# Optimization experiments

Hardware: AMD Instinct MI355X
Metric: run time of the kernel (lower is better)

## Reference

```python
"""Interleaved hybrid decoder trunk, DEPTH = 4 layers with pattern [A, B, C, A].

Layer i uses token mixer (i mod 3) alone:
  A: sliding-window (128) grouped-query softmax attention with per-head learned
     attention sinks and ALiBi distance penalties, evaluated in banded 128-blocks.
  B: stick-breaking attention (no softmax, no positional encoding, strictly
     causal), swept over 128-query blocks, log-space cumulative sums.
  C: RetNet multi-scale retention in chunkwise-recurrent form (chunk 128),
     per-head RMS normalisation and swish output gate.
Every mixer is followed by a dense squared-ReLU MLP (hidden 4*D_MODEL).
Pre-RMSNorm before each sub-layer, plain residual adds, final RMSNorm.

Input  x: (BATCH, SEQ, D_MODEL) float32
Output  : (BATCH, SEQ, D_MODEL)
"""
import jax, jax.numpy as jnp
from jax import lax

D_MODEL = 1024
BATCH = 4
SEQ = 4096
DEPTH = 4

N_MIXERS = 3
RMS_EPS = 1e-6
BLOCK = 128
NEG = -1e30

SWA_HEAD_DIM = 64
SWA_HEADS = D_MODEL // SWA_HEAD_DIM
SWA_KV_HEADS = SWA_HEADS // 8
SWA_GROUP = SWA_HEADS // SWA_KV_HEADS
WINDOW = 128

SB_HEAD_DIM = 64
SB_HEADS = D_MODEL // SB_HEAD_DIM

RET_QK_DIM = 256
RET_HEADS = D_MODEL // RET_QK_DIM
RET_V_DIM = 2 * RET_QK_DIM

D_FF = 4 * D_MODEL

N_A = len(range(0, DEPTH, N_MIXERS))
N_B = len(range(1, DEPTH, N_MIXERS))
N_C = len(range(2, DEPTH, N_MIXERS))


def rms_norm(x, g):
    xf = x.astype(jnp.float32)
    y = xf * lax.rsqrt(jnp.mean(xf * xf, axis=-1, keepdims=True) + RMS_EPS)
    return (y * g.astype(jnp.float32)).astype(x.dtype)


def alibi_slopes(n_heads):
    return jnp.exp2(-8.0 * jnp.arange(1, n_heads + 1, dtype=jnp.float32) / n_heads)


def swa_mixer(h, w_qkv, sinks, w_o):
    """Sliding-window GQA with attention sinks and ALiBi, banded blocks."""
    B_, T, _ = h.shape
    nb = T // BLOCK
    HD, KV, G = SWA_HEAD_DIM, SWA_KV_HEADS, SWA_GROUP
    qkv = h @ w_qkv
    q, k, v = jnp.split(qkv, [SWA_HEADS * HD, (SWA_HEADS + KV) * HD], axis=-1)
    q = q.reshape(B_, nb, BLOCK, KV, G, HD)
    k = k.reshape(B_, nb, BLOCK, KV, HD)
    v = v.reshape(B_, nb, BLOCK, KV, HD)

    def with_prev(a):
        prev = jnp.pad(a, ((0, 0), (1, 0), (0, 0), (0, 0), (0, 0)))[:, :-1]
        return jnp.concatenate([prev, a], axis=2)

    kb, vb = with_prev(k), with_prev(v)
    s = jnp.einsum('bnqkgd,bnskd->bnkgqs', q, kb).astype(jnp.float32) * (HD ** -0.5)

    blk = jnp.arange(nb)[:, None, None]
    qi = jnp.arange(BLOCK)[None, :, None]
    kj = jnp.arange(2 * BLOCK)[None, None, :]
    dist = BLOCK + qi - kj
    kpos = (blk - 1) * BLOCK + kj
    mask = (dist >= 0) & (dist < WINDOW) & (kpos >= 0)
    slopes = alibi_slopes(SWA_HEADS).reshape(1, 1, KV, G, 1, 1)
    bias = -slopes * dist.astype(jnp.float32)[None, :, None, None]
    logits = jnp.where(mask[None, :, None, None], s + bias, NEG)

    sink = sinks.astype(jnp.float32).reshape(1, 1, KV, G, 1, 1)
    m = jnp.maximum(jnp.max(logits, axis=-1, keepdims=True), sink)
    p = jnp.exp(logits - m)
    probs = p / (jnp.sum(p, axis=-1, keepdims=True) + jnp.exp(sink - m))
    o = jnp.einsum('bnkgqs,bnskd->bnqkgd', probs.astype(vb.dtype), vb)
    return o.reshape(B_, T, SWA_HEADS * HD) @ w_o


def stick_breaking_mixer(h, w_qkv, w_o):
    """Stick-breaking attention: A[t,s] = sigmoid(z_ts) * prod_{s<j<t} (1 - sigmoid(z_tj)), s < t."""
    B_, T, _ = h.shape
    HD, H = SB_HEAD_DIM, SB_HEADS
    qkv = (h @ w_qkv).reshape(B_, T, 3, H, HD)
    q = jnp.transpose(qkv[:, :, 0], (0, 2, 1, 3))
    k = jnp.transpose(qkv[:, :, 1], (0, 2, 1, 3))
    v = jnp.transpose(qkv[:, :, 2], (0, 2, 1, 3))
    scale = HD ** -0.5
    outs = []
    for n in range(T // BLOCK):
        q0, end = n * BLOCK, (n + 1) * BLOCK
        z = jnp.einsum('bhqd,bhsd->bhqs', q[:, :, q0:end], k[:, :, :end]).astype(jnp.float32) * scale
        t_pos = q0 + jnp.arange(BLOCK)[:, None]
        s_pos = jnp.arange(end)[None, :]
        causal = (s_pos < t_pos)[None, None]
        log_beta = jax.nn.log_sigmoid(z)
        log_1m_beta = jnp.where(causal, jax.nn.log_sigmoid(-z), 0.0)
        rest = lax.cumsum(log_1m_beta, axis=3, reverse=True) - log_1m_beta
        a = jnp.where(causal, jnp.exp(log_beta + rest), 0.0)
        outs.append(jnp.einsum('bhqs,bhsd->bhqd', a.astype(v.dtype), v[:, :, :end]))
    o = jnp.concatenate(outs, axis=2)
    return jnp.transpose(o, (0, 2, 1, 3)).reshape(B_, T, H * HD) @ w_o


def retention_mixer(h, w_in, w_o):
    """RetNet multi-scale retention, chunkwise-recurrent form, swish gate."""
    B_, T, _ = h.shape
    nc, C, H, dk, dv = T // BLOCK, BLOCK, RET_HEADS, RET_QK_DIM, RET_V_DIM
    proj = h @ w_in
    q, k, v, g = jnp.split(proj, [H * dk, 2 * H * dk, 2 * H * dk + H * dv], axis=-1)
    q = q.astype(jnp.float32).reshape(B_, nc, C, H, dk)
    k = k.astype(jnp.float32).reshape(B_, nc, C, H, dk) * (dk ** -0.5)
    v = v.astype(jnp.float32).reshape(B_, nc, C, H, dv)

    log_gamma = jnp.log1p(-jnp.exp2(-5.0 - jnp.arange(H, dtype=jnp.float32)))
    idx = jnp.arange(C)
    diff = idx[:, None] - idx[None, :]
    decay_mat = jnp.where(diff >= 0,
                          jnp.exp(log_gamma[:, None, None] * jnp.maximum(diff, 0).astype(jnp.float32)),
                          0.0)
    scores = jnp.einsum('bnihd,bnjhd->bnhij', q, k) * decay_mat
    o_inner = jnp.einsum('bnhij,bnjhe->bnihe', scores, v)
    q_decay = jnp.exp(log_gamma[:, None] * (idx + 1).astype(jnp.float32))
    k_decay = jnp.exp(log_gamma[:, None] * (C - 1 - idx).astype(jnp.float32))
    chunk_decay = jnp.exp(log_gamma * C)[None, :, None, None]
    kv_chunk = jnp.einsum('bnjhd,hj,bnjhe->bnhde', k, k_decay, v)

    def step(state, kv_n):
        return state * chunk_decay + kv_n, state

    init = jnp.zeros((B_, H, dk, dv), jnp.float32)
    _, prev_states = lax.scan(step, init, jnp.moveaxis(kv_chunk, 1, 0))
    prev_states = jnp.moveaxis(prev_states, 0, 1)
    o_cross = jnp.einsum('bnihd,hi,bnhde->bnihe', q, q_decay, prev_states)
    o = o_inner + o_cross
    o = o * lax.rsqrt(jnp.mean(o * o, axis=-1, keepdims=True) + RMS_EPS)
    o = o.reshape(B_, T, H * dv)
    y = jax.nn.silu(g.astype(jnp.float32)) * o
    return y.astype(h.dtype) @ w_o


def squared_relu_mlp(h, w_up, w_down):
    a = jax.nn.relu(h @ w_up)
    return (a * a) @ w_down


def setup_inputs(seed: int = 0) -> dict:
    key = jax.random.key(seed)
    ks = jax.random.split(key, 16)

    def dense(k, shape):
        return jax.random.normal(k, shape, jnp.float32) * (shape[-2] ** -0.5)

    def gain(k, shape):
        return 1.0 + 0.02 * jax.random.normal(k, shape, jnp.float32)

    swa_qkv_dim = (SWA_HEADS + 2 * SWA_KV_HEADS) * SWA_HEAD_DIM
    ret_in_dim = 2 * RET_HEADS * RET_QK_DIM + 2 * RET_HEADS * RET_V_DIM
    return {
        "x": jax.random.normal(ks[0], (BATCH, SEQ, D_MODEL), jnp.float32),
        "attn_norm": gain(ks[1], (DEPTH, D_MODEL)),
        "mlp_norm": gain(ks[2], (DEPTH, D_MODEL)),
        "final_norm": gain(ks[3], (D_MODEL,)),
        "swa_w_qkv": dense(ks[4], (N_A, D_MODEL, swa_qkv_dim)),
        "swa_sinks": 0.5 * jax.random.normal(ks[5], (N_A, SWA_HEADS), jnp.float32),
        "swa_w_o": dense(ks[6], (N_A, SWA_HEADS * SWA_HEAD_DIM, D_MODEL)),
        "sb_w_qkv": dense(ks[7], (N_B, D_MODEL, 3 * SB_HEADS * SB_HEAD_DIM)),
        "sb_w_o": dense(ks[8], (N_B, SB_HEADS * SB_HEAD_DIM, D_MODEL)),
        "ret_w_in": dense(ks[9], (N_C, D_MODEL, ret_in_dim)),
        "ret_w_o": dense(ks[10], (N_C, RET_HEADS * RET_V_DIM, D_MODEL)),
        "mlp_w_up": dense(ks[11], (DEPTH, D_MODEL, D_FF)),
        "mlp_w_down": dense(ks[12], (DEPTH, D_FF, D_MODEL)),
    }


def reference(x, attn_norm, mlp_norm, final_norm, swa_w_qkv, swa_sinks, swa_w_o,
              sb_w_qkv, sb_w_o, ret_w_in, ret_w_o, mlp_w_up, mlp_w_down):
    h = x
    for i in range(DEPTH):
        kind, j = i % N_MIXERS, i // N_MIXERS
        u = rms_norm(h, attn_norm[i])
        if kind == 0:
            mix = swa_mixer(u, swa_w_qkv[j], swa_sinks[j], swa_w_o[j])
        elif kind == 1:
            mix = stick_breaking_mixer(u, sb_w_qkv[j], sb_w_o[j])
        else:
            mix = retention_mixer(u, ret_w_in[j], ret_w_o[j])
        h = h + mix
        h = h + squared_relu_mlp(rms_norm(h, mlp_norm[i]), mlp_w_up[i], mlp_w_down[i])
    return rms_norm(h, final_norm)
```

## Files before the change

### kernel.hip

```cpp
#include <hip/hip_runtime.h>
#include <hip/hip_cooperative_groups.h>
#include <cstdio>
#include <cstdint>
namespace cg = cooperative_groups;
namespace pg8 {
#define PG8_LAS __attribute__((address_space(3)))
typedef unsigned short bf16_t;
typedef short bf16x8 __attribute__((ext_vector_type(8)));
typedef float f32x4 __attribute__((ext_vector_type(4)));
typedef unsigned u32x4 __attribute__((ext_vector_type(4)));
constexpr int BM = 256, BK = 64, HALF = 128, HTB = HALF * BK * 2  , STAGE_BYTES = 8 * HTB, NXCD = 8, WGM = 8;

__host__ __device__ __forceinline__ int lds_byte(int r, int c) { const int st = (r >> 4) * 2 + (c >> 5), rr = r & 15, cc = c & 31, ob = rr * 64 + cc * 2; return st * 1024 + (ob ^ (((ob >> 9) & 1) << 5)); }
__host__ __device__ __forceinline__ void stage_rc(int b, int& R, int& C) { const int st = b / 1024, sb = b % 1024, swz = sb ^ (((sb >> 9) & 1) << 5); R = (st >> 1) * 16 + swz / 64; C = (st & 1) * 32 + (swz % 64) / 2; }
__host__ __device__ __forceinline__ int perm32(int rho) { const int n = rho >> 4, i = rho & 15; return 8 * (i >> 2) + 4 * n + (i & 3); }

struct Unit { int pm, pn; };
struct Gemm { const bf16_t* A; const bf16_t* Bt; int M, N, K; };

struct StaticOrder {
    int nM, nN, nwg, G, c;
    __host__ __device__ void init(int M, int N, int G_, int c_) { nM = M / BM; nN = N / BM; nwg = nM * nN; G = G_; c = c_; }
    __host__ __device__ bool next(int i, Unit& u) const {
        const long L = (long)i * G + c; if (L >= nwg) return false;
// ... 381 lines not shown
#pragma unroll
        for (int d = 0; d < 64; ++d) acc[d] = 0.f;
        float carry = 0.f;
        for (int s = t - 1; s >= 0; --s) {
            const bf16* kp = qkv + (size_t)(m - (t - s)) * 3072 + 1024 + head * 64; const bf16* vp = kp + 1024;
            float z = 0.f;
#pragma unroll
            for (int c = 0; c < 8; ++c) { const u32x4 w = ((const u32x4*)kp)[c]; float k8[8]; UNPACK8(k8, w);
#pragma unroll
                for (int e = 0; e < 8; ++e) z += q[8 * c + e] * k8[e]; }
            const float sp = fmaxf(z, 0.f) + __logf(1.f + __expf(-fabsf(z)));
            const float p = __expf(z - sp + carry);
            carry -= sp;
#pragma unroll
            for (int c = 0; c < 8; ++c) { const u32x4 w = ((const u32x4*)vp)[c]; float v8[8]; UNPACK8(v8, w);
#pragma unroll
                for (int e = 0; e < 8; ++e) acc[8 * c + e] += p * v8[e]; }
        }
        u32x4* op = (u32x4*)(o + (size_t)m * 1024 + head * 64);
#pragma unroll
        for (int c = 0; c < 8; ++c) { u32x4 w; w.x = cvt_pk_bf16(acc[8 * c], acc[8 * c + 1]); w.y = cvt_pk_bf16(acc[8 * c + 2], acc[8 * c + 3]);
            w.z = cvt_pk_bf16(acc[8 * c + 4], acc[8 * c + 5]); w.w = cvt_pk_bf16(acc[8 * c + 6], acc[8 * c + 7]); op[c] = w; }
    }
}
__device__ __forceinline__ void ret_naive(const bf16* qk, bf16* vo, int gtid, int gthreads) {
    for (int idx = gtid; idx < 16 * 512 * 16; idx += gthreads) {
        const int dqi = idx & 15, e = (idx >> 4) & 511, bh = idx >> 13, b = bh >> 2, h = bh & 3;
        const float gamma = 1.f - exp2f(-5.f - (float)h);
        float S[16];
#pragma unroll
        for (int j = 0; j < 16; ++j) S[j] = 0.f;
        for (int t = 0; t < SEQ; ++t) {
            const size_t row = (size_t)b * SEQ + t;
            const u32x4* qp = (const u32x4*)(qk + row * 2048 + h * 256 + dqi * 16);
            const u32x4* kp = (const u32x4*)(qk + row * 2048 + 1024 + h * 256 + dqi * 16);
            bf16* vp = vo + row * 2048 + h * 512 + e;
            const float v = __uint_as_float((unsigned)(*vp) << 16);
            float q16[16], k16[16];
            { const u32x4 w0 = qp[0], w1 = qp[1]; UNPACK8(q16, w0); UNPACK8(q16 + 8, w1); }
            { const u32x4 w0 = kp[0], w1 = kp[1]; UNPACK8(k16, w0); UNPACK8(k16 + 8, w1); }
            float part = 0.f;
#pragma unroll
            for (int j = 0; j < 16; ++j) { S[j] = gamma * S[j] + k16[j] * v; part += q16[j] * S[j]; }
            part += __shfl_xor(part, 1); part += __shfl_xor(part, 2); part += __shfl_xor(part, 4); part += __shfl_xor(part, 8);
            if (dqi == 0) *vp = (bf16)(cvt_pk_bf16(part, 0.f) & 0xffffu);
        }
    }
}

typedef short bf16x8 __attribute__((ext_vector_type(8)));
typedef short s16x4 __attribute__((ext_vector_type(4)));
typedef float f32x16 __attribute__((ext_vector_type(16)));
#define MFMA32(a, b, c) __builtin_amdgcn_mfma_f32_32x32x16_bf16((a), (b), (c), 0, 0, 0)
__device__ __forceinline__ s16x4 tr16(const LAS unsigned char* p) { return __builtin_bit_cast(s16x4, __builtin_amdgcn_ds_read_tr16_b64_v4i16((LAS s16x4*)p)); }
__device__ __forceinline__ bf16x8 pack8(const float* a) {
    u32x4 w; w.x = cvt_pk_bf16(a[0], a[1]); w.y = cvt_pk_bf16(a[2], a[3]); w.z = cvt_pk_bf16(a[4], a[5]); w.w = cvt_pk_bf16(a[6], a[7]);
    return __builtin_bit_cast(bf16x8, w);
}
constexpr int SB_ROW = 144, SB_TILE = 64 * SB_ROW;
__device__ __forceinline__ void sb_phase(const bf16* qkv, bf16* o, LAS unsigned char* lds, int vcu, int G, int tid) {
    const int lane = tid & 63, wave = __builtin_amdgcn_readfirstlane(tid >> 6), r32 = lane & 31, hi = lane >> 5;
    const int srow = tid >> 3, sch = tid & 7;
    const int i16 = lane & 15, tq = i16 >> 2, tp = i16 & 3, blk = (lane >> 4) & 1;
    const int vtr_off = (4 * hi + tq) * SB_ROW + (16 * blk + 4 * tp) * 2;
    LAS unsigned* flg = (LAS unsigned*)(lds + 4 * SB_TILE);
    for (int P = vcu; P < 512; P += G) {
        const int bh = P >> 3, jj = P & 7, b = bh >> 4, h = bh & 15;
        for (int half = 0; half < 2; ++half) {
            const int jq = half ? 15 - jj : jj;
            const size_t mb = (size_t)b * SEQ;
            const bf16* kbase = qkv + mb * 3072 + 1024 + h * 64; const bf16* vbase = kbase + 1024;
            const int tq0 = 256 * jq + 32 * wave;
            bf16x8 qf[4];
            { const bf16* qp = qkv + (mb + tq0 + r32) * 3072 + h * 64 + 8 * hi;
#pragma unroll
              for (int d0 = 0; d0 < 4; ++d0) qf[d0] = *(const bf16x8*)(qp + 16 * d0); }
            f32x16 o0, o1;
#pragma unroll
            for (int r = 0; r < 16; ++r) { o0[r] = 0.f; o1[r] = 0.f; }
            float carry = 0.f; bool mydone = false;
            const int nst = 4 * jq + 4;
            { const size_t roff = (size_t)(64 * (nst - 1) + srow) * 3072 + sch * 8;
              const u32x4 kk = *(const u32x4*)(kbase + roff), vv = *(const u32x4*)(vbase + roff);
              *(LAS u32x4*)(lds + srow * SB_ROW + sch * 16) = kk; *(LAS u32x4*)(lds + 2 * SB_TILE + srow * SB_ROW + sch * 16) = vv; }
            __syncthreads();
            for (int st = nst - 1, it = 0; st >= 0; --st, ++it) {
                const int cb = it & 1;
                const LAS unsigned char* Kb = lds + cb * SB_TILE; const LAS unsigned char* Vb = lds + 2 * SB_TILE + cb * SB_TILE;
                u32x4 kk, vv;
                if (st > 0) { const size_t roff = (size_t)(64 * (st - 1) + srow) * 3072 + sch * 8; kk = *(const u32x4*)(kbase + roff); vv = *(const u32x4*)(vbase + roff); }
                if (64 * st < tq0 + 32 && !mydone) {
                    const bool diag = (64 * st + 63 >= tq0);
#pragma unroll
                    for (int sub = 1; sub >= 0; --sub) {
                        f32x16 p;
#pragma unroll
                        for (int r = 0; r < 16; ++r) p[r] = 0.f;
                        const LAS unsigned char* kp = Kb + (32 * sub + r32) * SB_ROW + 16 * hi;
#pragma unroll
                        for (int d0 = 0; d0 < 4; ++d0) p = MFMA32(*(const LAS bf16x8*)(kp + 32 * d0), qf[d0], p);
                        float l[16]; const int sg0 = 64 * st + 32 * sub + 4 * hi, tg = tq0 + r32;
#pragma unroll
                        for (int r = 0; r < 16; ++r) {
                            const float z = p[r]; const float e = __builtin_amdgcn_exp2f(z); float lg = __builtin_amdgcn_logf(1.f + e); lg = z > 32.f ? z : lg;
                            const bool valid = !diag || (sg0 + (r & 3) + 8 * (r >> 2) < tg);
                            l[r] = valid ? -lg : 0.f;
                        }
                        float gs[4], ot[4], ps[4];
#pragma unroll
                        for (int g = 0; g < 4; ++g) { gs[g] = (l[4 * g] + l[4 * g + 1]) + (l[4 * g + 2] + l[4 * g + 3]); ot[g] = __shfl_xor(gs[g], 32); ps[g] = gs[g] + ot[g]; }
                        float T[4]; T[3] = 0.f; T[2] = ps[3]; T[1] = ps[3] + ps[2]; T[0] = T[1] + ps[1];
                        const float total = T[0] + ps[0];
                        float A[16];
#pragma unroll
                        for (int g = 0; g < 4; ++g) {
                            const float base = carry + T[g] + (hi == 0 ? ot[g] : 0.f);
                            const float i3 = base + l[4 * g + 3], i2 = i3 + l[4 * g + 2], i1 = i2 + l[4 * g + 1], i0 = i1 + l[4 * g];
                            A[4 * g + 3] = __builtin_amdgcn_exp2f(p[4 * g + 3] + i3); A[4 * g + 2] = __builtin_amdgcn_exp2f(p[4 * g + 2] + i2);
                            A[4 * g + 1] = __builtin_amdgcn_exp2f(p[4 * g + 1] + i1); A[4 * g] = __builtin_amdgcn_exp2f(p[4 * g] + i0);
                        }
                        if (diag) {
#pragma unroll
                            for (int r = 0; r < 16; ++r) A[r] = (sg0 + (r & 3) + 8 * (r >> 2) < tg) ? A[r] : 0.f;
                        }
                        carry += total;
                        const bf16x8 pf0 = pack8(A), pf1 = pack8(A + 8);
#pragma unroll
                        for (int s = 0; s < 2; ++s) {
                            const LAS unsigned char* vp = Vb + (32 * sub + 16 * s) * SB_ROW + vtr_off;
                            const s16x4 a0 = tr16(vp), a1 = tr16(vp + 8 * SB_ROW), b0 = tr16(vp + 64), b1 = tr16(vp + 64 + 8 * SB_ROW);
                            const bf16x8 vf0 = __builtin_shufflevector(a0, a1, 0, 1, 2, 3, 4, 5, 6, 7), vf1 = __builtin_shufflevector(b0, b1, 0, 1, 2, 3, 4, 5, 6, 7);
                            o0 = MFMA32(vf0, s ? pf1 : pf0, o0); o1 = MFMA32(vf1, s ? pf1 : pf0, o1);
                        }
                    }
                }
                if (64 * st < tq0 + 32) mydone = __all(carry <= -150.f);
                if (lane == 0) flg[(it & 1) * 8 + wave] = mydone ? 1u : 0u;
                if (st > 0) { LAS unsigned char* Kn = lds + (cb ^ 1) * SB_TILE; *(LAS u32x4*)(Kn + srow * SB_ROW + sch * 16) = kk; *(LAS u32x4*)(Kn + 2 * SB_TILE + srow * SB_ROW + sch * 16) = vv; }
                __syncthreads();
                { const u32x4 f0 = *(const LAS u32x4*)(flg + (it & 1) * 8), f1 = *(const LAS u32x4*)(flg + (it & 1) * 8 + 4);
                  if ((f0.x & f0.y & f0.z & f0.w & f1.x & f1.y & f1.z & f1.w) != 0u) break; }
            }
            bf16* op = o + (mb + tq0 + r32) * 1024 + h * 64 + 4 * hi;
#pragma unroll
            for (int g = 0; g < 4; ++g) {
                u32x2 w0, w1; w0.x = cvt_pk_bf16(o0[4 * g], o0[4 * g + 1]); w0.y = cvt_pk_bf16(o0[4 * g + 2], o0[4 * g + 3]);
                w1.x = cvt_pk_bf16(o1[4 * g], o1[4 * g + 1]); w1.y = cvt_pk_bf16(o1[4 * g + 2], o1[4 * g + 3]);
                *(u32x2*)(op + 8 * g) = w0; *(u32x2*)(op + 32 + 8 * g) = w1;
            }
        }
    }
}

__device__ __forceinline__ void swa_phase(const bf16* qkv, const float* sinks, bf16* o, LAS unsigned char* lds, int vcu, int G, int tid) {
    const int lane = tid & 63, wave = __builtin_amdgcn_readfirstlane(tid >> 6), r32 = lane & 31, hi = lane >> 5;
    const int i16 = lane & 15, tq = i16 >> 2, tp = i16 & 3, blk = (lane >> 4) & 1;
    const int vtr_off = (4 * hi + tq) * SB_ROW + (16 * blk + 4 * tp) * 2;
    LAS unsigned char* Kb = lds; LAS unsigned char* Vb = lds + 256 * SB_ROW;
    for (int u = vcu; u < 256; u += G) {
        const int kv = u & 1, n = (u >> 1) & 31, b = u >> 6;
        const int head = kv * 8 + wave;
        const float slope = exp2f(-0.5f * (float)(head + 1)), sink = sinks[head];
        __syncthreads();
#pragma unroll
        for (int c4 = 0; c4 < 4; ++c4) {
            const int idx = tid + NTHREADS * c4, kr = idx >> 3, ch = idx & 7;
            u32x4 kk = (u32x4){0u, 0u, 0u, 0u}, vv = kk;
            if (n > 0 || kr >= 128) { const bf16* p = qkv + ((size_t)b * SEQ + 128 * (n - 1) + kr) * 1280 + 1024 + kv * 64 + ch * 8; kk = *(const u32x4*)p; vv = *(const u32x4*)(p + 128); }
            *(LAS u32x4*)(Kb + kr * SB_ROW + ch * 16) = kk; *(LAS u32x4*)(Vb + kr * SB_ROW + ch * 16) = vv;
        }
        __syncthreads();
        for (int sb = 0; sb < 4; ++sb) {
            const size_t qrow = (size_t)b * SEQ + 128 * n + 32 * sb + r32;
            bf16x8 qf[4];
            { const bf16* qp = qkv + qrow * 1280 + head * 64 + 8 * hi;
#pragma unroll
              for (int d0 = 0; d0 < 4; ++d0) qf[d0] = *(const bf16x8*)(qp + 16 * d0); }
            const int kl = 128 + 32 * sb + r32;
            float lg[5][16]; float mx = sink;
#pragma unroll
            for (int kt = 0; kt < 5; ++kt) {
                f32x16 p;
#pragma unroll
                for (int r = 0; r < 16; ++r) p[r] = 0.f;
                const LAS unsigned char* kp = Kb + (32 * (sb + kt) + r32) * SB_ROW + 16 * hi;
#pragma unroll
                for (int d0 = 0; d0 < 4; ++d0) p = MFMA32(*(const LAS bf16x8*)(kp + 32 * d0), qf[d0], p);
#pragma unroll
                for (int r = 0; r < 16; ++r) {
                    const int kvl = 32 * (sb + kt) + (r & 3) + 8 * (r >> 2) + 4 * hi, dist = kl - kvl;
                    const bool valid = dist >= 0 && dist < 128 && (n > 0 || kvl >= 128);
                    const float v = valid ? p[r] - slope * (float)dist : -1e30f;
                    lg[kt][r] = v; mx = fmaxf(mx, v);
                }
            }
            mx = fmaxf(mx, __shfl_xor(mx, 32));
            float l = 0.f;
            f32x16 o0, o1;
#pragma unroll
            for (int r = 0; r < 16; ++r) { o0[r] = 0.f; o1[r] = 0.f; }
#pragma unroll
            for (int kt = 0; kt < 5; ++kt) {
#pragma unroll
                for (int r = 0; r < 16; ++r) { const float e = __expf(lg[kt][r] - mx); lg[kt][r] = e; l += e; }
                const bf16x8 pf0 = pack8(&lg[kt][0]), pf1 = pack8(&lg[kt][8]);
#pragma unroll
                for (int s = 0; s < 2; ++s) {
                    const LAS unsigned char* vp = Vb + (32 * (sb + kt) + 16 * s) * SB_ROW + vtr_off;
                    const s16x4 a0 = tr16(vp), a1 = tr16(vp + 8 * SB_ROW), b0 = tr16(vp + 64), b1 = tr16(vp + 64 + 8 * SB_ROW);
                    const bf16x8 vf0 = __builtin_shufflevector(a0, a1, 0, 1, 2, 3, 4, 5, 6, 7), vf1 = __builtin_shufflevector(b0, b1, 0, 1, 2, 3, 4, 5, 6, 7);
                    o0 = MFMA32(vf0, s ? pf1 : pf0, o0); o1 = MFMA32(vf1, s ? pf1 : pf0, o1);
                }
            }
            l += __shfl_xor(l, 32);
            const float inv = 1.f / (l + __expf(sink - mx));
            bf16* op = o + qrow * 1024 + head * 64 + 4 * hi;
#pragma unroll
            for (int g = 0; g < 4; ++g) {
                u32x2 w0, w1; w0.x = cvt_pk_bf16(o0[4 * g] * inv, o0[4 * g + 1] * inv); w0.y = cvt_pk_bf16(o0[4 * g + 2] * inv, o0[4 * g + 3] * inv);
                w1.x = cvt_pk_bf16(o1[4 * g] * inv, o1[4 * g + 1] * inv); w1.y = cvt_pk_bf16(o1[4 * g + 2] * inv, o1[4 * g + 3] * inv);
                *(u32x2*)(op + 8 * g) = w0; *(u32x2*)(op + 32 + 8 * g) = w1;
            }
        }
    }
}

__device__ __forceinline__ void ret_scores(bf16* qk, bf16* sc, int vcu, int G, int tid) {
    const int lane = tid & 63, wave = __builtin_amdgcn_readfirstlane(tid >> 6), r32 = lane & 31, hi = lane >> 5;
    const int it = wave >> 1, jh = wave & 1;
    for (int u = vcu; u < 512; u += G) {
        const int bh = u >> 5, n = u & 31, b = bh >> 2, h = bh & 3;
        const float lg = log2f(1.f - exp2f(-5.f - (float)h));
        const size_t row0 = (size_t)b * SEQ + n * 128;
        const bf16* qp = qk + (row0 + 32 * it + r32) * 2048 + h * 256 + 8 * hi;
        bf16x8 qf[16];
#pragma unroll
        for (int ks = 0; ks < 16; ++ks) qf[ks] = *(const bf16x8*)(qp + 16 * ks);
#pragma unroll
        for (int jt2 = 0; jt2 < 2; ++jt2) {
            const int jt = 2 * jh + jt2;
            if (jt <= it) {
                const bf16* kp = qk + (row0 + 32 * jt + r32) * 2048 + 1024 + h * 256 + 8 * hi;
                f32x16 p;
#pragma unroll
                for (int r = 0; r < 16; ++r) p[r] = 0.f;
#pragma unroll
                for (int ks = 0; ks < 16; ++ks) p = MFMA32(*(const bf16x8*)(kp + 16 * ks), qf[ks], p);
                const int i = 32 * it + r32;
                bf16* sp = sc + (size_t)u * 16384 + (size_t)(it * 8 + 2 * jt) * 512 + r32 * 8 + 4 * hi;
#pragma unroll
                for (int g = 0; g < 4; ++g) {
                    float v[4];
#pragma unroll
                    for (int e = 0; e < 4; ++e) { const int j = 32 * jt + 8 * g + 4 * hi + e; v[e] = (i >= j) ? p[4 * g + e] * exp2f((float)(i - j) * lg) : 0.f; }
                    u32x2 w; w.x = cvt_pk_bf16(v[0], v[1]); w.y = cvt_pk_bf16(v[2], v[3]);
                    *(u32x2*)(sp + (g >> 1) * 512 + (g & 1) * 256) = w;
                }
            }
        }
        __syncthreads();
        if (jh == 0) {
            char* qc = (char*)(qk + row0 * 2048 + h * 256) + (size_t)(it * 32 + hi) * 4096 + r32 * 16;
#pragma unroll
            for (int ks = 0; ks < 16; ++ks) *(bf16x8*)(qc + ks * 8192) = qf[ks];
        }
    }
}
constexpr int RT_ST_ROW = 528, RT_V_ROW = 80, RT_K_ROW = 144;
constexpr int RT_OFF_ST = 0, RT_OFF_V = 32 * RT_ST_ROW, RT_OFF_VD = RT_OFF_V + 128 * RT_V_ROW, RT_OFF_K = RT_OFF_VD + 128 * RT_V_ROW, RT_SLAB = 64 * RT_K_ROW;
__device__ __forceinline__ void ret_scan(const bf16* qk, bf16* vo, const bf16* sc, float* ssqo, LAS unsigned char* lds, int vcu, int G, int tid) {
    const int lane = tid & 63, wave = __builtin_amdgcn_readfirstlane(tid >> 6), r32 = lane & 31, hi = lane >> 5;
    const int i16 = lane & 15, tq = i16 >> 2, tp = i16 & 3, blk = (lane >> 4) & 1;
    const int trv = (8 * hi + tq) * RT_V_ROW + (16 * blk + 4 * tp) * 2, trk = (8 * hi + tq) * RT_K_ROW + (16 * blk + 4 * tp) * 2;
    const int vj = tid >> 2, vch = tid & 3;
    const int krj = lane >> 3, kch = lane & 7, uw = wave & 3;
    const bool owave = wave < 4;
    LAS unsigned char* slab = lds + RT_OFF_K + uw * RT_SLAB;
    for (int u = vcu; u < 256; u += G) {
        const int bh = u >> 4, es = u & 15, b = bh >> 2, h = bh & 3, e0 = 32 * es;
        const float lg = log2f(1.f - exp2f(-5.f - (float)h)), cdec = exp2f(128.f * lg);
        const float kd = exp2f((float)(127 - vj) * lg);
        const size_t rowb = (size_t)b * SEQ;
        const int i = 32 * uw + r32;
        const float qd = exp2f((float)(i + 1) * lg);
        f32x16 st0, st1;
#pragma unroll
        for (int r = 0; r < 16; ++r) { st0[r] = 0.f; st1[r] = 0.f; }
        u32x4 kreg[16], vreg; bf16x8 qreg[16], sreg[8];
        unsigned offq = (unsigned)(hi * 4096 + r32 * 16), offs = (unsigned)(lane * 16), offk = (unsigned)(krj * 2048 + 8 * kch) * 2u, offv = (unsigned)(vj * 2048 + 8 * vch) * 2u;
        unsigned offo = (unsigned)(i * 2048 + 4 * hi) * 2u, offsq = (unsigned)(i * 64) * 4u;
        const char* const qbase = (const char*)(qk + rowb * 2048 + h * 256);
        const char* const kbase = (const char*)(qk + rowb * 2048 + 1024 + h * 256 + 64 * uw);
        const char* const sbase = (const char*)(sc + (size_t)(bh * 32) * 16384);
        char* const vbase = (char*)(vo + rowb * 2048 + h * 512 + e0);
        char* const sqbase = (char*)(ssqo + (rowb * 4 + h) * 16 + es);
#define RT_LOAD_K(nn, half) do { const char* kb_ = kbase + (size_t)(128 * (nn) + 64 * (half)) * 4096; _Pragma("unroll") for (int c8 = 0; c8 < 8; ++c8) \
            kreg[8 * (half) + c8] = *(const u32x4*)(kb_ + c8 * 32768 + offk); } while (0)
#define RT_LOAD_QS(nn) do { const char* qb_ = qbase + (size_t)(128 * (nn) + 32 * uw) * 4096; \
            _Pragma("unroll") for (int ks = 0; ks < 16; ++ks) qreg[ks] = *(const bf16x8*)(qb_ + 8192 * ks + offq); \
            const char* sb_ = sbase + (size_t)(nn) * 32768 + uw * 8192; \
            _Pragma("unroll") for (int ks = 0; ks < 8; ++ks) if (ks < 2 * uw + 2) sreg[ks] = *(const bf16x8*)(sb_ + 1024 * ks + offs); } while (0)
#define RT_LOAD_V(nn) do { vreg = *(const u32x4*)(vbase + (size_t)(128 * (nn)) * 4096 + offv); } while (0)
#define RT_WRITE_V() do { *(LAS u32x4*)(lds + RT_OFF_V + vj * RT_V_ROW + vch * 16) = vreg; float f8[8]; UNPACK8(f8, vreg); \
            u32x4 wd; wd.x = cvt_pk_bf16(f8[0] * kd, f8[1] * kd); wd.y = cvt_pk_bf16(f8[2] * kd, f8[3] * kd); wd.z = cvt_pk_bf16(f8[4] * kd, f8[5] * kd); wd.w = cvt_pk_bf16(f8[6] * kd, f8[7] * kd); \
            *(LAS u32x4*)(lds + RT_OFF_VD + vj * RT_V_ROW + vch * 16) = wd; } while (0)
        __syncthreads();
// ... 59 lines not shown
                        st0 = MFMA32(kf0, vf, st0); st1 = MFMA32(kf1, vf, st1);
                    }
                }
                RT_BAR();
                { LAS unsigned char* wp = lds + RT_OFF_ST + r32 * RT_ST_ROW + (64 * uw + 4 * hi) * 2;
#pragma unroll
                  for (int g = 0; g < 4; ++g) {
                    u32x2 w0, w1; w0.x = cvt_pk_bf16(st0[4 * g], st0[4 * g + 1]); w0.y = cvt_pk_bf16(st0[4 * g + 2], st0[4 * g + 3]);
                    w1.x = cvt_pk_bf16(st1[4 * g], st1[4 * g + 1]); w1.y = cvt_pk_bf16(st1[4 * g + 2], st1[4 * g + 3]);
                    *(LAS u32x2*)(wp + 16 * g) = w0; *(LAS u32x2*)(wp + 64 + 16 * g) = w1;
                  } }
                if (n < 31) RT_WRITE_V();
            }
        }
#undef RT_BAR
#undef RT_LOAD_K
#undef RT_LOAD_QS
#undef RT_LOAD_V
#undef RT_WRITE_V
    }
}

#define XB_TMO      128
#define XB_XCNT(j)  (256  + 64 * (j))
#define XB_XSUB(j)  (1280 + 64 * (j))
#define XB_XGEN(j)  (2304 + 64 * (j))
#define XB_TOP      3328
#define XB_TOPGEN   3392
#define XCD_BAR_WORDS 3456
#define XB_SPIN_CAP (1u << 18)

__device__ __forceinline__ unsigned xb_ld(unsigned* p)              { return __hip_atomic_load(p, __ATOMIC_RELAXED, __HIP_MEMORY_SCOPE_AGENT); }
__device__ __forceinline__ unsigned xb_add(unsigned* p, unsigned v) { return __hip_atomic_fetch_add(p, v, __ATOMIC_RELAXED, __HIP_MEMORY_SCOPE_AGENT); }
__device__ __forceinline__ unsigned xb_xcc_id() { return (unsigned)__builtin_amdgcn_s_getreg((3 << 11) | 20) & 0xFu; }
#define XB_SPIN(cond, bar) do { unsigned _sp = 0; while (cond) { __builtin_amdgcn_s_sleep(1); \
    if ((++_sp & 255u) == 0u) { if (xb_ld(&(bar)[XB_TMO])) break; if (_sp > XB_SPIN_CAP) { atomicAdd(&(bar)[XB_TMO], 1u); break; } } } } while (0)

struct XcdBarrier {
    unsigned* bar; unsigned x;
    volatile LAS unsigned* st;
};

__device__ __forceinline__ XcdBarrier xcd_barrier_post(unsigned* bar, volatile LAS unsigned* st) {
    XcdBarrier b; b.bar = bar; b.x = xb_xcc_id(); b.st = st;
    if (threadIdx.x == 0) (void)xb_add(&bar[XB_XCNT(b.x)], 1u);
    return b;
}
__device__ __forceinline__ void xcd_barrier_complete(unsigned* bar, unsigned x, unsigned& nloc, unsigned& nx) {
    const unsigned G = gridDim.x * gridDim.y * gridDim.z;
    unsigned sum, cnt, mine, sp = 0u;
    for (;;) {
        sum = 0u; cnt = 0u; mine = 0u;
#pragma unroll
        for (unsigned j = 0; j < 16; ++j) { const unsigned c = xb_ld(&bar[XB_XCNT(j)]); sum += c; cnt += (c > 0u) ? 1u : 0u; mine = (j == x) ? c : mine; }
        if (sum == G) break;
        __builtin_amdgcn_s_sleep(1);
        if ((++sp & 255u) == 0u) { if (xb_ld(&bar[XB_TMO])) break; if (sp > XB_SPIN_CAP) { atomicAdd(&bar[XB_TMO], 1u); break; } }
    }
    nloc = mine > 0u ? mine : 1u; nx = cnt > 0u ? cnt : 1u;
}

__device__ __forceinline__ void xcd_barrier(const XcdBarrier& b) {
    asm volatile("s_waitcnt vmcnt(0)" ::: "memory");
    __syncthreads();
    if (threadIdx.x == 0) {
        unsigned* bar = b.bar;
        __builtin_amdgcn_s_waitcnt(0);
        unsigned nloc = b.st[0], nx = b.st[1];
        if (nloc == 0u) { xcd_barrier_complete(bar, b.x, nloc, nx); b.st[0] = nloc; b.st[1] = nx; }
        const unsigned old = xb_add(&bar[XB_XSUB(b.x)], 1u);
        const unsigned gen = old / nloc;
        if (old + 1u == (gen + 1u) * nloc) {
            __builtin_amdgcn_fence(__ATOMIC_RELEASE, "agent");
            asm volatile("s_waitcnt vmcnt(0)" ::: "memory");
            const unsigned og = xb_add(&bar[XB_TOP], 1u);
            const unsigned tg = og / nx;
            if (og + 1u == (tg + 1u) * nx) xb_add(&bar[XB_TOPGEN], 1u);
            else XB_SPIN(xb_ld(&bar[XB_TOPGEN]) == tg, bar);
            __builtin_amdgcn_fence(__ATOMIC_ACQUIRE, "agent");
            xb_add(&bar[XB_XGEN(b.x)], 1u);
            asm volatile("s_waitcnt vmcnt(0)" ::: "memory");
        } else {
            XB_SPIN(xb_ld(&bar[XB_XGEN(b.x)]) == gen, bar);
            __builtin_amdgcn_fence(__ATOMIC_ACQUIRE, "agent");
            asm volatile("s_waitcnt vmcnt(0)" ::: "memory");
        }
    }
    __syncthreads();
}

#define FILL_RS_TABLE(S_, kk_) do { _Pragma("unroll") for (int ui_ = 0; ui_ < 4; ++ui_) { pg8::Unit u_; kk_[ui_] = -1; \
        if (S_.next(ui_, u_)) { kk_[ui_] = u_.pm; if (tl_ < 256) rstab[ui_ * 256 + tl_] = row_rs(ssq, u_.pm * 256 + tl_); } } __syncthreads(); } while (0)
__global__ void __launch_bounds__(NTHREADS, 2) mega(Args a) {
    extern __shared__ __attribute__((aligned(16))) unsigned char lds_raw[];
    LAS unsigned char* lds = (LAS unsigned char*)lds_raw;
    cg::grid_group grid = cg::this_grid();
    const int tid = threadIdx.x, lane0 = tid & 63, wave = __builtin_amdgcn_readfirstlane(tid >> 6);
    const int G = gridDim.x, bx = blockIdx.x;
    const int gw = bx * NWAVES + wave, NGW = G * NWAVES, gthreads = G * NTHREADS;
    const int vcu = (G % 8 == 0) ? (bx % 8) * (G / 8) + bx / 8 : bx;
    unsigned char* ws = a.ws;
    float* ssq = (float*)(ws + WS_SSQ); bf16* hb = (bf16*)(ws + WS_HB);
    unsigned char* R = ws + WS_R;

    volatile LAS unsigned* xb_st = (volatile LAS unsigned*)(lds + 131072 + 64);
    LAS float* rstab = (LAS float*)(lds + 131072 + 256);
    if (tid < 2) xb_st[tid] = 0u;
    unsigned* barw = (unsigned*)(ws + WS_BAR);
    __syncthreads();
    const XcdBarrier xbar = xcd_barrier_post(barw, xb_st);
    const bool has_slack = (G < 320) && (2 * G > 320);
    convert_layer(a, 0, has_slack ? 1 : 15, lds, gw, NGW, wave, lane0);
    for (int m = gw; m < M; m += 2 * NGW) {
        const int lane = lane0; const int m1 = m + NGW; const bool two = m1 < M;
        const f32x4* xr0 = (const f32x4*)(a.in[0] + (size_t)m * D) + lane; const f32x4* xr1 = (const f32x4*)(a.in[0] + (size_t)(two ? m1 : m) * D) + lane;
        f32x4 v0[4], v1[4];
#pragma unroll
        for (int j = 0; j < 4; ++j) { v0[j] = __builtin_nontemporal_load(xr0 + 64 * j); v1[j] = __builtin_nontemporal_load(xr1 + 64 * j); }
        float s0 = 0.f, s1 = 0.f;
        unsigned long long* o0 = (unsigned long long*)(hb + (size_t)m * D) + lane; unsigned long long* o1 = (unsigned long long*)(hb + (size_t)m1 * D) + lane;
#pragma unroll
        for (int j = 0; j < 4; ++j) {
            s0 += (v0[j][0] * v0[j][0] + v0[j][1] * v0[j][1]) + (v0[j][2] * v0[j][2] + v0[j][3] * v0[j][3]);
            s1 += (v1[j][0] * v1[j][0] + v1[j][1] * v1[j][1]) + (v1[j][2] * v1[j][2] + v1[j][3] * v1[j][3]);
            o0[64 * j] = (unsigned long long)cvt_pk_bf16(v0[j][0], v0[j][1]) | ((unsigned long long)cvt_pk_bf16(v0[j][2], v0[j][3]) << 32);
            if (two) o1[64 * j] = (unsigned long long)cvt_pk_bf16(v1[j][0], v1[j][1]) | ((unsigned long long)cvt_pk_bf16(v1[j][2], v1[j][3]) << 32);
        }
        s0 = wave_sum(s0); s1 = wave_sum(s1);
        if (lane < 16) { ssq[(size_t)m * 16 + lane] = (lane == 0) ? s0 : 0.f; if (two) ssq[(size_t)m1 * 16 + lane] = (lane == 0) ? s1 : 0.f; }
    }
    if (a.ws == nullptr) grid.sync();
    xcd_barrier(xbar);

    for (int i = 0; i < DEPTH; ++i) {
        const int kind = i % 3, j = i / 3;
        unsigned char* wb = ws + ((i & 1) ? WS_WB1 : WS_WB0);
        int tl_ = threadIdx.x; asm volatile("" : "+v"(tl_));
        const int lane = tl_ & 63, gtid = bx * NTHREADS + tl_;
        {
            const int n_in = kind == 0 ? 1280 : (kind == 1 ? 3072 : 4096);
            pg8::Gemm g{hb, (const bf16*)(wb + WB_IN), M, n_in, D}; pg8::StaticOrder S; S.init(M, n_in, G, bx);
            int kk[4]; FILL_RS_TABLE(S, kk);
            EpiRowScale<0> E{(bf16*)R, kind == 2 ? 2048 : n_in, ssq, kind == 2 ? 2048 : 0, (size_t)(R_V / 2), rstab, kk[0], kk[1], kk[2], kk[3]};
            pg8::gemm_phase<EpiRowScale<0>, pg8::StaticOrder, true, true>(lds, g, S, E);
            if (kind == 0 && has_slack) {
                const int first = S.nwg - G;
                if (bx >= first) { convert_layer(a, i, 14, lds, (bx - first) * NWAVES + wave, (G - first) * NWAVES, wave, lane);
                    if (i + 1 < DEPTH) convert_layer(a, i + 1, 15, lds, (bx - first) * NWAVES + wave, (G - first) * NWAVES, wave, lane); }
            }
        }
        xcd_barrier(xbar);
        if (i + 1 < DEPTH && !(kind == 0 && has_slack)) { convert_layer(a, i + 1, (has_slack && (i + 1) % 3 == 0) ? 1 : 15, lds, gw, NGW, wave, lane); __syncthreads(); }
        if (kind == 0) swa_phase((const bf16*)R, a.in[5] + j * 16, (bf16*)(R + R_O), lds, vcu, G, tl_);
        else if (kind == 1) sb_phase((const bf16*)R, (bf16*)(R + R_O), lds, vcu, G, tl_);
        else {
            ret_scores((bf16*)R, (bf16*)(ws + WS_SC), vcu, G, tl_);
            xcd_barrier(xbar);
            ret_scan((const bf16*)R, (bf16*)(R + R_V), (const bf16*)(ws + WS_SC), (float*)(ws + WS_SSQO), lds, vcu, G, tl_);
            xcd_barrier(xbar);
            pg8::Gemm g{hb, (const bf16*)(wb + WB_IN) + (size_t)4096 * D, M, 2048, D}; pg8::StaticOrder S; S.init(M, 2048, G, bx);
            EpiGate E{(bf16*)R, (const bf16*)(R + R_V), ssq, (const float*)(ws + WS_SSQO)};
            pg8::gemm_phase<EpiGate, pg8::StaticOrder, true, true>(lds, g, S, E);
        }
        xcd_barrier(xbar);
        {
            const int k_o = kind == 2 ? 2048 : 1024;
            pg8::Gemm g{kind == 2 ? (const bf16*)R : (const bf16*)(R + R_O), (const bf16*)(wb + WB_O), M, D, k_o}; pg8::StaticOrder S; S.init(M, D, G, bx);
            EpiRes<false> E{nullptr, hb, ssq}; pg8::gemm_phase<EpiRes<false>, pg8::StaticOrder, true, true>(lds, g, S, E);
        }
        xcd_barrier(xbar);
        {
            pg8::Gemm g{hb, (const bf16*)(wb + WB_UP), M, FF, D}; pg8::StaticOrder S; S.init(M, FF, G, bx);
            int kk[4]; FILL_RS_TABLE(S, kk);
            EpiRowScale<1> E{(bf16*)R, FF, ssq, 0, 0, rstab, kk[0], kk[1], kk[2], kk[3]};
            pg8::gemm_phase<EpiRowScale<1>, pg8::StaticOrder, true, true>(lds, g, S, E);
        }
        xcd_barrier(xbar);
        {
            pg8::Gemm g{(const bf16*)R, (const bf16*)(wb + WB_DOWN), M, D, FF}; pg8::StaticOrder S; S.init(M, D, G, bx);
            EpiRes<false> E{nullptr, hb, ssq};
            pg8::gemm_phase<EpiRes<false>, pg8::StaticOrder, true, true>(lds, g, S, E);
        }
        xcd_barrier(xbar);
    }
    for (int m = gw; m < M; m += NGW) {
        const float rs = row_rs(ssq, m); const int lane = lane0;
        const u32x4* hr = (const u32x4*)(hb + (size_t)m * D) + lane; const f32x4* gr = (const f32x4*)a.in[3] + 2 * lane; f32x4* orow = (f32x4*)(a.out + (size_t)m * D) + 2 * lane;
#pragma unroll
        for (int jj = 0; jj < 2; ++jj) { const u32x4 hv = hr[64 * jj]; const f32x4 g0 = gr[128 * jj], g1 = gr[128 * jj + 1];
            const f32x4 v0 = (f32x4){bflo(hv.x), bfhi(hv.x), bflo(hv.y), bfhi(hv.y)}, v1 = (f32x4){bflo(hv.z), bfhi(hv.z), bflo(hv.w), bfhi(hv.w)};
            __builtin_nontemporal_store(v0 * rs * g0, orow + 128 * jj); __builtin_nontemporal_store(v1 * rs * g1, orow + 128 * jj + 1); }
    }
}

extern "C" void kernel_launch(void* const* d_in, const int* in_sizes, int n_in, void* d_out, int out_size, void* d_ws, size_t ws_size, hipStream_t stream) {
    static int grid = 0;
    if (grid == 0) {
        if (n_in != 13 || out_size != M * D || ws_size < WS_END) { fprintf(stderr, "kernel_launch: unexpected shapes (n_in %d out %d ws %zu)\n", n_in, out_size, ws_size); grid = -1; return; }
        int dev = 0, cus = 0, per_cu = 0;
        hipGetDevice(&dev); hipDeviceGetAttribute(&cus, hipDeviceAttributeMultiprocessorCount, dev);
        hipFuncSetAttribute((const void*)mega, hipFuncAttributeMaxDynamicSharedMemorySize, LDS_BYTES);
        if (hipOccupancyMaxActiveBlocksPerMultiprocessor(&per_cu, (const void*)mega, NTHREADS, LDS_BYTES) != hipSuccess || per_cu < 1) { fprintf(stderr, "kernel_launch: occupancy query gave %d\n", per_cu); per_cu = 1; }
        (void)hipGetLastError();
        grid = cus * per_cu;
        fprintf(stderr, "kernel_launch: grid %d (cus %d x %d)\n", grid, cus, per_cu);
    }
    if (grid < 0) return;
    Args a{};
    for (int i = 0; i < 13; ++i) a.in[i] = (const float*)d_in[i];
    a.out = (float*)d_out; a.ws = (unsigned char*)d_ws;
    if (hipMemsetAsync((char*)d_ws + WS_BAR, 0, XCD_BAR_WORDS * 4, stream) != hipSuccess) { fprintf(stderr, "kernel_launch: memset of the barrier words failed\n"); return; }
    void* args[] = {&a};
    hipError_t e = hipLaunchCooperativeKernel((const void*)mega, dim3(grid), dim3(NTHREADS), args, LDS_BYTES, stream);
    if (e != hipSuccess) fprintf(stderr, "cooperative launch failed: %s (grid %d)\n", hipGetErrorString(e), grid);
}
```

Baseline: 1.832 ms.

## Make stick-breaking phase wave-independent with per-wave LDS slabs

Adds a new stick-breaking attention phase where each wave independently owns a 32-query tile and streams K/V blocks backwards through its own private LDS slab, with register prefetch of the next block. This removes the workgroup-wide __syncthreads and shared-flag early-exit voting of the old block-level version, so each wave can stop as soon as its own carry saturates. In exchange, K/V tiles are reloaded separately by each wave rather than shared across the workgroup, which raises global and L2 traffic, and a wave does not synchronise its own LDS writes with reads of the previous slab contents.

```diff
diff --git a/kernel.hip b/kernel.hip
--- a/kernel.hip
+++ b/kernel.hip
@@ -557,6 +557,88 @@
     }
 }
 
+constexpr int SBW_SLAB = 2 * 32 * SB_ROW;
+__device__ __forceinline__ void sb_phase_w(const bf16* qkv, bf16* o, LAS unsigned char* lds, int vcu, int G, int tid) {
+    const int lane = tid & 63, wave = __builtin_amdgcn_readfirstlane(tid >> 6), r32 = lane & 31, hi = lane >> 5;
+    const int i16 = lane & 15, tq = i16 >> 2, tp = i16 & 3, blk = (lane >> 4) & 1;
+    const int vtr_off = (4 * hi + tq) * SB_ROW + (16 * blk + 4 * tp) * 2;
+    LAS unsigned char* Ks = lds + wave * SBW_SLAB; LAS unsigned char* Vs = Ks + 32 * SB_ROW;
+    const int srow = lane >> 3, sch = lane & 7;
+    for (int T = vcu * NWAVES + wave; T < 64 * 128; T += G * NWAVES) {
+        const int bh = T >> 7, qb = T & 127, b = bh >> 4, h = bh & 15;
+        const size_t mb = (size_t)b * SEQ;
+        const bf16* kbase = qkv + mb * 3072 + 1024 + h * 64 + (size_t)srow * 3072 + sch * 8; const bf16* vbase = kbase + 1024;
+        const int tg = 32 * qb + r32;
+        bf16x8 qf[4];
+        { const bf16* qp = qkv + (mb + tg) * 3072 + h * 64 + 8 * hi;
+#pragma unroll
+          for (int d0 = 0; d0 < 4; ++d0) qf[d0] = *(const bf16x8*)(qp + 16 * d0); }
+        f32x16 o0, o1;
+#pragma unroll
+        for (int r = 0; r < 16; ++r) { o0[r] = 0.f; o1[r] = 0.f; }
+        float carry = 0.f;
+        u32x4 kreg[4], vreg[4];
+#pragma unroll
+        for (int c = 0; c < 4; ++c) { const size_t ro = (size_t)(32 * qb + 8 * c) * 3072; kreg[c] = *(const u32x4*)(kbase + ro); vreg[c] = *(const u32x4*)(vbase + ro); }
+        for (int t = qb; t >= 0; --t) {
+#pragma unroll
+            for (int c = 0; c < 4; ++c) { *(LAS u32x4*)(Ks + (srow + 8 * c) * SB_ROW + sch * 16) = kreg[c]; *(LAS u32x4*)(Vs + (srow + 8 * c) * SB_ROW + sch * 16) = vreg[c]; }
+            if (t > 0) {
+#pragma unroll
+                for (int c = 0; c < 4; ++c) { const size_t ro = (size_t)(32 * (t - 1) + 8 * c) * 3072; kreg[c] = *(const u32x4*)(kbase + ro); vreg[c] = *(const u32x4*)(vbase + ro); }
+            }
+            const bool diag = (t == qb);
+            f32x16 p;
+#pragma unroll
+            for (int r = 0; r < 16; ++r) p[r] = 0.f;
+            const LAS unsigned char* kp = Ks + r32 * SB_ROW + 16 * hi;
+#pragma unroll
+            for (int d0 = 0; d0 < 4; ++d0) p = MFMA32(*(const LAS bf16x8*)(kp + 32 * d0), qf[d0], p);
+            float l[16]; const int sg0 = 32 * t + 4 * hi;
+#pragma unroll
+            for (int r = 0; r < 16; ++r) {
+                const float z = p[r]; const float e = __builtin_amdgcn_exp2f(z); float lg = __builtin_amdgcn_logf(1.f + e); lg = z > 32.f ? z : lg;
+                const bool valid = !diag || (sg0 + (r & 3) + 8 * (r >> 2) < tg);
+                l[r] = valid ? -lg : 0.f;
+            }
+            float gs[4], ot[4], ps[4];
+#pragma unroll
+            for (int g = 0; g < 4; ++g) { gs[g] = (l[4 * g] + l[4 * g + 1]) + (l[4 * g + 2] + l[4 * g + 3]); ot[g] = __shfl_xor(gs[g], 32); ps[g] = gs[g] + ot[g]; }
+            float Tt[4]; Tt[3] = 0.f; Tt[2] = ps[3]; Tt[1] = ps[3] + ps[2]; Tt[0] = Tt[1] + ps[1];
+            const float total = Tt[0] + ps[0];
+            float A[16];
+#pragma unroll
+            for (int g = 0; g < 4; ++g) {
+                const float base = carry + Tt[g] + (hi == 0 ? ot[g] : 0.f);
+                const float i3 = base + l[4 * g + 3], i2 = i3 + l[4 * g + 2], i1 = i2 + l[4 * g + 1], i0 = i1 + l[4 * g];
+                A[4 * g + 3] = __builtin_amdgcn_exp2f(p[4 * g + 3] + i3); A[4 * g + 2] = __builtin_amdgcn_exp2f(p[4 * g + 2] + i2);
+                A[4 * g + 1] = __builtin_amdgcn_exp2f(p[4 * g + 1] + i1); A[4 * g] = __builtin_amdgcn_exp2f(p[4 * g] + i0);
+            }
+            if (diag) {
+#pragma unroll
+                for (int r = 0; r < 16; ++r) A[r] = (sg0 + (r & 3) + 8 * (r >> 2) < tg) ? A[r] : 0.f;
+            }
+            carry += total;
+            const bf16x8 pf0 = pack8(A), pf1 = pack8(A + 8);
+#pragma unroll
+            for (int s = 0; s < 2; ++s) {
+                const LAS unsigned char* vp = Vs + 16 * s * SB_ROW + vtr_off;
+                const s16x4 a0 = tr16(vp), a1 = tr16(vp + 8 * SB_ROW), b0 = tr16(vp + 64), b1 = tr16(vp + 64 + 8 * SB_ROW);
+                const bf16x8 vf0 = __builtin_shufflevector(a0, a1, 0, 1, 2, 3, 4, 5, 6, 7), vf1 = __builtin_shufflevector(b0, b1, 0, 1, 2, 3, 4, 5, 6, 7);
+                o0 = MFMA32(vf0, s ? pf1 : pf0, o0); o1 = MFMA32(vf1, s ? pf1 : pf0, o1);
+            }
+            if (__all(carry <= -150.f)) break;
+        }
+        bf16* op = o + (mb + tg) * 1024 + h * 64 + 4 * hi;
+#pragma unroll
+        for (int g = 0; g < 4; ++g) {
+            u32x2 w0, w1; w0.x = cvt_pk_bf16(o0[4 * g], o0[4 * g + 1]); w0.y = cvt_pk_bf16(o0[4 * g + 2], o0[4 * g + 3]);
+            w1.x = cvt_pk_bf16(o1[4 * g], o1[4 * g + 1]); w1.y = cvt_pk_bf16(o1[4 * g + 2], o1[4 * g + 3]);
+            *(u32x2*)(op + 8 * g) = w0; *(u32x2*)(op + 32 + 8 * g) = w1;
+        }
+    }
+}
+
 __device__ __forceinline__ void swa_phase(const bf16* qkv, const float* sinks, bf16* o, LAS unsigned char* lds, int vcu, int G, int tid) {
     const int lane = tid & 63, wave = __builtin_amdgcn_readfirstlane(tid >> 6), r32 = lane & 31, hi = lane >> 5;
     const int i16 = lane & 15, tq = i16 >> 2, tp = i16 & 3, blk = (lane >> 4) & 1;
@@ -922,7 +1004,7 @@
         xcd_barrier(xbar);
         if (i + 1 < DEPTH && !(kind == 0 && has_slack)) { convert_layer(a, i + 1, (has_slack && (i + 1) % 3 == 0) ? 1 : 15, lds, gw, NGW, wave, lane); __syncthreads(); }
         if (kind == 0) swa_phase((const bf16*)R, a.in[5] + j * 16, (bf16*)(R + R_O), lds, vcu, G, tl_);
-        else if (kind == 1) sb_phase((const bf16*)R, (bf16*)(R + R_O), lds, vcu, G, tl_);
+        else if (kind == 1) sb_phase_w((const bf16*)R, (bf16*)(R + R_O), lds, vcu, G, tl_);
         else {
             ret_scores((bf16*)R, (bf16*)(ws + WS_SC), vcu, G, tl_);
             xcd_barrier(xbar);
```

Result: no change. 1.802 ms (-1.6%).
